# Kernel tuning notes

Measured on AMD Instinct MI355X. Metric: run time of the kernel, lower is better.

Reference implementation:

```python
"""Hybrid autoregressive decoder trunk: DEPTH interleaved layers (layer i uses token mixer i mod 3).

Mixers: A = chunked causal gMLP spatial gating, B = LongNet-style dilated causal sliding-window
attention (3 head groups, merged by softmax denominators), C = FoX forgetting attention.
Every layer: macaron half-step SwiGLU FFN -> token mixer (+ 4-head memory cross-attention
in the same combined projection) -> half-step SwiGLU FFN, all with sandwich RMSNorm.

Inputs:  x (BATCH, SEQ, D_MODEL) f32, mem (BATCH, 256, D_MODEL) f32, positions (BATCH, SEQ) int32,
         plus learned parameters (see setup_inputs).
Output:  (BATCH, SEQ, D_MODEL)
"""
import jax, jax.numpy as jnp
from jax import lax

D_MODEL = 1024
BATCH = 8
SEQ = 4096
DEPTH = 4

N_MEM = 256
HEAD_DIM = 64
N_MIX_HEADS = 12
MIX_WIDTH = N_MIX_HEADS * HEAD_DIM
N_MEM_HEADS = 4
MEM_WIDTH = N_MEM_HEADS * HEAD_DIM
D_FF = 2816
CHUNK = 128
BLOCK_Q = 128
ROPE_THETA = 10000.0
DILATED_GROUPS = ((128, 1), (512, 4), (2048, 16))
HEADS_PER_DIL_GROUP = N_MIX_HEADS // len(DILATED_GROUPS)
DIL_OUT_WIDTH = HEADS_PER_DIL_GROUP * HEAD_DIM
RMS_EPS = 1e-6
LN_EPS = 1e-5
NEG_INF = -1e30
ATTN_SCALE = HEAD_DIM ** -0.5
MAX_POS_OFFSET = 1024
N_NORMS = 6

N_A = (DEPTH + 2) // 3
N_B = (DEPTH + 1) // 3
N_C = DEPTH // 3
A_IN = 2 * MIX_WIDTH + MEM_WIDTH
A_OUT = MIX_WIDTH + MEM_WIDTH
B_IN = 3 * MIX_WIDTH + MEM_WIDTH
B_OUT = DIL_OUT_WIDTH + MEM_WIDTH
C_IN = 3 * MIX_WIDTH + N_MIX_HEADS + MEM_WIDTH
C_OUT = MIX_WIDTH + MEM_WIDTH


def rms_norm(x, g):
    xf = x.astype(jnp.float32)
    y = xf * lax.rsqrt(jnp.mean(xf * xf, axis=-1, keepdims=True) + RMS_EPS)
    return (y * g.astype(jnp.float32)).astype(x.dtype)


def layer_norm(x, g):
    xf = x.astype(jnp.float32)
    mu = jnp.mean(xf, axis=-1, keepdims=True)
    var = jnp.mean(jnp.square(xf - mu), axis=-1, keepdims=True)
    return ((xf - mu) * lax.rsqrt(var + LN_EPS) * g.astype(jnp.float32)).astype(x.dtype)


def swiglu_ffn(x, w_gate_up, w_down):
    gate, up = jnp.split(x @ w_gate_up, 2, axis=-1)
    return (jax.nn.silu(gate) * up) @ w_down


def rope_tables(positions):
    inv_freq = ROPE_THETA ** (-jnp.arange(0, HEAD_DIM, 2, dtype=jnp.float32) / HEAD_DIM)
    ang = positions.astype(jnp.float32)[..., None] * inv_freq
    return jnp.cos(ang), jnp.sin(ang)


def apply_rope(t, cos, sin):
    c = cos[:, :, None, :].astype(t.dtype)
    s = sin[:, :, None, :].astype(t.dtype)
    t1, t2 = jnp.split(t, 2, axis=-1)
    return jnp.concatenate([t1 * c - t2 * s, t2 * c + t1 * s], axis=-1)


def memory_attention(q_mem, mem_n, w_mem_kv):
    B, S, _ = q_mem.shape
    k, v = jnp.split(mem_n @ w_mem_kv, 2, axis=-1)
    q = q_mem.reshape(B, S, N_MEM_HEADS, HEAD_DIM)
    k = k.reshape(B, -1, N_MEM_HEADS, HEAD_DIM)
    v = v.reshape(B, -1, N_MEM_HEADS, HEAD_DIM)
    s = jnp.einsum('bqhd,bkhd->bhqk', q, k).astype(jnp.float32) * ATTN_SCALE
    p = jax.nn.softmax(s, axis=-1).astype(v.dtype)
    return jnp.einsum('bhqk,bkhd->bqhd', p, v).reshape(B, S, MEM_WIDTH)


def mixer_a(h, mem_n, w_mem_kv, w_in, spatial_w, spatial_b, v_norm_g, w_out):
    B, S, _ = h.shape
    proj = h @ w_in
    uv, q_mem = proj[..., :2 * MIX_WIDTH], proj[..., 2 * MIX_WIDTH:]
    u, v = jnp.split(jax.nn.gelu(uv), 2, axis=-1)
    v = layer_norm(v, v_norm_g).reshape(B, S // CHUNK, CHUNK, N_MIX_HEADS, HEAD_DIM)
    w_causal = spatial_w * jnp.tril(jnp.ones((CHUNK, CHUNK), spatial_w.dtype))
    mixed = jnp.einsum('gts,bcsgd->bctgd', w_causal, v) + spatial_b.T[None, None, :, :, None]
    gated = u * mixed.reshape(B, S, MIX_WIDTH)
    y = jnp.concatenate([gated, memory_attention(q_mem, mem_n, w_mem_kv)], axis=-1)
    return y @ w_out


def dilated_window_attention(q, k, v, window, dilation):
    '''q,k,v: (B, S, H, Dh), rotary applied. Query t attends to t, t-d, ..., t-window.
    Returns outputs (B, S, H, Dh) and log softmax denominators (B, S, H).'''
    B, S, H, Dh = q.shape
    span = window // dilation
    L = S // dilation
    nb = -(-L // span)
    Lp = nb * span

    def to_blocks(t):
        t = t.reshape(B, L, dilation, H, Dh).transpose(0, 2, 1, 3, 4)
        t = jnp.pad(t, ((0, 0), (0, 0), (0, Lp - L), (0, 0), (0, 0)))
        return t.reshape(B, dilation, nb, span, H, Dh)

    def with_prev(t):
        prev = jnp.pad(t, ((0, 0), (0, 0), (1, 0), (0, 0), (0, 0), (0, 0)))[:, :, :-1]
        return jnp.concatenate([prev, t], axis=3)

    qb = to_blocks(q)
    kk = with_prev(to_blocks(k))
    vv = with_prev(to_blocks(v))
    s = jnp.einsum('brnqhd,brnkhd->brnhqk', qb, kk).astype(jnp.float32) * ATTN_SCALE
    qi = jnp.arange(span)[:, None] + span
    ki = jnp.arange(2 * span)[None, :]
    dist = qi - ki
    band = (dist >= 0) & (dist <= span)
    first = jnp.arange(nb)[:, None, None] == 0
    valid = band[None] & ~(first & (ki < span)[None])
    s = jnp.where(valid[None, None, :, None], s, NEG_INF)
    m = jnp.max(s, axis=-1, keepdims=True)
    p = jnp.exp(s - m)
    denom = jnp.sum(p, axis=-1, keepdims=True)
    out = jnp.einsum('brnhqk,brnkhd->brnqhd', (p / denom).astype(v.dtype), vv)
    lse = (m + jnp.log(denom))[..., 0]
    out = out.reshape(B, dilation, Lp, H, Dh)[:, :, :L].transpose(0, 2, 1, 3, 4).reshape(B, S, H, Dh)
    lse = lse.transpose(0, 1, 2, 4, 3).reshape(B, dilation, Lp, H)[:, :, :L]
    lse = lse.transpose(0, 2, 1, 3).reshape(B, S, H)
    return out, lse


def mixer_b(h, mem_n, w_mem_kv, cos, sin, w_in, w_out):
    B, S, _ = h.shape
    q, k, v, q_mem = jnp.split(h @ w_in, [MIX_WIDTH, 2 * MIX_WIDTH, 3 * MIX_WIDTH], axis=-1)
    q = apply_rope(q.reshape(B, S, N_MIX_HEADS, HEAD_DIM), cos, sin)
    k = apply_rope(k.reshape(B, S, N_MIX_HEADS, HEAD_DIM), cos, sin)
    v = v.reshape(B, S, N_MIX_HEADS, HEAD_DIM)
    outs, lses = [], []
    for g, (window, dilation) in enumerate(DILATED_GROUPS):
        hs = slice(g * HEADS_PER_DIL_GROUP, (g + 1) * HEADS_PER_DIL_GROUP)
        o, l = dilated_window_attention(q[:, :, hs], k[:, :, hs], v[:, :, hs], window, dilation)
        outs.append(o)
        lses.append(l)
    wts = jax.nn.softmax(jnp.stack(lses, axis=0), axis=0)
    merged = jnp.sum(wts[..., None].astype(v.dtype) * jnp.stack(outs, axis=0), axis=0)
    merged = merged.reshape(B, S, DIL_OUT_WIDTH)
    y = jnp.concatenate([merged, memory_attention(q_mem, mem_n, w_mem_kv)], axis=-1)
    return y @ w_out


def forgetting_attention(q, k, v, log_f):
    B, S, H, Dh = q.shape
    c = jnp.cumsum(log_f.astype(jnp.float32), axis=1).transpose(0, 2, 1)
    q_idx = jnp.arange(BLOCK_Q)
    outs = []
    for i in range(S // BLOCK_Q):
        lo, hi = i * BLOCK_Q, (i + 1) * BLOCK_Q
        s = jnp.einsum('bqhd,bkhd->bhqk', q[:, lo:hi], k[:, :hi]).astype(jnp.float32) * ATTN_SCALE
        s = s + c[:, :, lo:hi, None] - c[:, :, None, :hi]
        causal = (lo + q_idx)[:, None] >= jnp.arange(hi)[None, :]
        p = jax.nn.softmax(jnp.where(causal, s, NEG_INF), axis=-1).astype(v.dtype)
        outs.append(jnp.einsum('bhqk,bkhd->bqhd', p, v[:, :hi]))
    return jnp.concatenate(outs, axis=1)


def mixer_c(h, mem_n, w_mem_kv, w_in, forget_bias, w_out):
    B, S, _ = h.shape
    q, k, v, f_logit, q_mem = jnp.split(
        h @ w_in, [MIX_WIDTH, 2 * MIX_WIDTH, 3 * MIX_WIDTH, 3 * MIX_WIDTH + N_MIX_HEADS], axis=-1)
    log_f = jax.nn.log_sigmoid(f_logit.astype(jnp.float32) + forget_bias.astype(jnp.float32))
    heads = lambda t: t.reshape(B, S, N_MIX_HEADS, HEAD_DIM)
    att = forgetting_attention(heads(q), heads(k), heads(v), log_f).reshape(B, S, MIX_WIDTH)
    y = jnp.concatenate([att, memory_attention(q_mem, mem_n, w_mem_kv)], axis=-1)
    return y @ w_out


def setup_inputs(seed: int = 0) -> dict:
    key = jax.random.key(seed)
    ks = jax.random.split(key, 20)
    f32 = jnp.float32

    def dense(k, shape, fan_in):
        return jax.random.normal(k, shape, f32) * fan_in ** -0.5

    def gain(k, shape):
        return 1.0 + 0.02 * jax.random.normal(k, shape, f32)

    x = jax.random.normal(ks[0], (BATCH, SEQ, D_MODEL), f32)
    mem = jax.random.normal(ks[1], (BATCH, N_MEM, D_MODEL), f32)
    offset = jax.random.randint(ks[2], (BATCH, 1), 0, MAX_POS_OFFSET, dtype=jnp.int32)
    positions = (offset + jnp.arange(SEQ, dtype=jnp.int32)[None, :]).astype(jnp.int32)
    return {
        'x': x,
        'mem': mem,
        'positions': positions,
        'norm_g': gain(ks[3], (DEPTH, N_NORMS, D_MODEL)),
        'mem_norm_g': gain(ks[4], (DEPTH, D_MODEL)),
        'w_mem_kv': dense(ks[5], (DEPTH, D_MODEL, 2 * MEM_WIDTH), D_MODEL),
        'ffn_w_gate_up': dense(ks[6], (DEPTH, 2, D_MODEL, 2 * D_FF), D_MODEL),
        'ffn_w_down': dense(ks[7], (DEPTH, 2, D_FF, D_MODEL), D_FF),
        'a_w_in': dense(ks[8], (N_A, D_MODEL, A_IN), D_MODEL),
        'a_spatial_w': dense(ks[9], (N_A, N_MIX_HEADS, CHUNK, CHUNK), CHUNK),
        'a_spatial_b': gain(ks[10], (N_A, N_MIX_HEADS, CHUNK)),
        'a_v_norm_g': gain(ks[11], (N_A, MIX_WIDTH)),
        'a_w_out': dense(ks[12], (N_A, A_OUT, D_MODEL), A_OUT),
        'b_w_in': dense(ks[13], (N_B, D_MODEL, B_IN), D_MODEL),
        'b_w_out': dense(ks[14], (N_B, B_OUT, D_MODEL), B_OUT),
        'c_w_in': dense(ks[15], (N_C, D_MODEL, C_IN), D_MODEL),
        'c_forget_bias': jax.random.uniform(ks[16], (N_C, N_MIX_HEADS), f32, 1.0, 5.0),
        'c_w_out': dense(ks[17], (N_C, C_OUT, D_MODEL), C_OUT),
    }


def reference(x, mem, positions, norm_g, mem_norm_g, w_mem_kv, ffn_w_gate_up, ffn_w_down,
              a_w_in, a_spatial_w, a_spatial_b, a_v_norm_g, a_w_out,
              b_w_in, b_w_out, c_w_in, c_forget_bias, c_w_out):
    cos, sin = rope_tables(positions)
    for i in range(DEPTH):
        kind, j = i % 3, i // 3
        g = norm_g[i]
        x = x + 0.5 * rms_norm(swiglu_ffn(rms_norm(x, g[0]), ffn_w_gate_up[i, 0], ffn_w_down[i, 0]), g[1])
        h = rms_norm(x, g[2])
        mem_n = rms_norm(mem, mem_norm_g[i])
        if kind == 0:
            y = mixer_a(h, mem_n, w_mem_kv[i], a_w_in[j], a_spatial_w[j], a_spatial_b[j],
                        a_v_norm_g[j], a_w_out[j])
        elif kind == 1:
            y = mixer_b(h, mem_n, w_mem_kv[i], cos, sin, b_w_in[j], b_w_out[j])
        else:
            y = mixer_c(h, mem_n, w_mem_kv[i], c_w_in[j], c_forget_bias[j], c_w_out[j])
        x = x + rms_norm(y, g[3])
        x = x + 0.5 * rms_norm(swiglu_ffn(rms_norm(x, g[4]), ffn_w_gate_up[i, 1], ffn_w_down[i, 1]), g[5])
    return x
```

## Files before the change

kernel.hip:

```cpp
#include <hip/hip_runtime.h>
#include <hip/hip_cooperative_groups.h>
#include <cstdio>
#include <cstdint>
namespace cg = cooperative_groups;
#define DI __device__ __forceinline__
DI unsigned pk2(float lo, float hi) { typedef float f2_t __attribute__((ext_vector_type(2))); typedef __bf16 b2_t __attribute__((ext_vector_type(2))); f2_t v = {lo, hi}; b2_t b = __builtin_convertvector(v, b2_t); return __builtin_bit_cast(unsigned, b); }
DI float bflo(unsigned w) { return __uint_as_float(w << 16); }
DI float bfhi(unsigned w) { return __uint_as_float(w & 0xffff0000u); }
namespace pg8 {
#define PG8_LAS __attribute__((address_space(3)))
typedef unsigned short bf16_t;
typedef short bf16x8 __attribute__((ext_vector_type(8)));
typedef float f32x4 __attribute__((ext_vector_type(4)));
typedef unsigned u32x4 __attribute__((ext_vector_type(4)));
constexpr int BM = 256, BK = 64, HALF = 128, HTB = HALF * BK * 2  , STAGE_BYTES = 8 * HTB, NXCD = 8, WGM = 8;

__host__ __device__ __forceinline__ int lds_byte(int r, int c) { const int st = (r >> 4) * 2 + (c >> 5), rr = r & 15, cc = c & 31, ob = rr * 64 + cc * 2; return st * 1024 + (ob ^ (((ob >> 9) & 1) << 5)); }
__host__ __device__ __forceinline__ void stage_rc(int b, int& R, int& C) { const int st = b / 1024, sb = b % 1024, swz = sb ^ (((sb >> 9) & 1) << 5); R = (st >> 1) * 16 + swz / 64; C = (st & 1) * 32 + (swz % 64) / 2; }
__host__ __device__ __forceinline__ int perm32(int rho) { const int n = rho >> 4, i = rho & 15; return 8 * (i >> 2) + 4 * n + (i & 3); }

struct Unit { int pm, pn; };
struct Gemm { const bf16_t* A; const bf16_t* Bt; int M, N, K; };

struct StaticOrder {
// ... 131 lines not shown
    unsigned voffA[2], voffB[2];
#pragma unroll
    for (int i = 0; i < 2; ++i) { int R, C; stage_rc(tid * 16 + i * 8192, R, C); const int Rb = Epi::PERM ? ((R & ~31) + perm32(R & 31)) : R;
        voffA[i] = (unsigned)(R * K + C) * 2u; voffB[i] = (unsigned)(Rb * K + C) * 2u; }
    const size_t kstep = (size_t)(BK * 2);
    const size_t hstep = (size_t)HALF * K * 2;
    const size_t tstep = 2 * hstep;
    const unsigned ldsw = (unsigned)wid * 1024u;
    const int aoff = lds_byte(wr * 64 + fr, fq * 8), boff = lds_byte(wc * 32 + fr, fq * 8);
#define PG8_SA(b, h) (((b) * 2 + (h)) * HTB)
#define PG8_SB(b, h) ((4 + (b) * 2 + (h)) * HTB)
#define PG8_STAGE(bufoff, gbase, voff) do { _Pragma("unroll") for (int _i = 0; _i < 2; ++_i) \
        __builtin_amdgcn_global_load_lds((const unsigned*)((const char*)(gbase) + (voff)[_i]), (PG8_LAS unsigned*)(lds + (bufoff) + ldsw + _i * 8192), 16, 0, 0); } while (0)
#define PG8_LDA(dst, b, h) do { _Pragma("unroll") for (int m = 0; m < 4; ++m) _Pragma("unroll") for (int k = 0; k < 2; ++k) dst[m][k] = *(const PG8_LAS bf16x8*)(lds + PG8_SA(b, h) + aoff + m * 2048 + k * 1024); } while (0)
#define PG8_LDB(dst, b, h) do { _Pragma("unroll") for (int n = 0; n < 2; ++n) _Pragma("unroll") for (int k = 0; k < 2; ++k) dst[n][k] = *(const PG8_LAS bf16x8*)(lds + PG8_SB(b, h) + boff + n * 2048 + k * 1024); } while (0)
#define PG8_MMA(ai, bj, At, Bt) do { __builtin_amdgcn_s_setprio(1); _Pragma("unroll") for (int m = 0; m < 4; ++m) _Pragma("unroll") for (int n = 0; n < 2; ++n) _Pragma("unroll") for (int k = 0; k < 2; ++k) \
        acc[ai][bj][m][n] = __builtin_amdgcn_mfma_f32_16x16x32_bf16(Bt[n][k], At[m][k], acc[ai][bj][m][n], 0, 0, 0); __builtin_amdgcn_s_setprio(0); } while (0)
#define PG8_WAIT_V(n) asm volatile("s_waitcnt vmcnt(" #n ")" ::: "memory")
#define PG8_WAIT_L(n) asm volatile("s_waitcnt lgkmcnt(" #n ")" ::: "memory")
#define PG8_BAR __builtin_amdgcn_s_barrier()
#define PG8_SCHED __builtin_amdgcn_sched_barrier(0)
    Unit cur, nxt; int ui = 0;
    if (!S.next(0, cur)) return;
    f32x4 acc[2][2][4][2];
#pragma unroll
    for (int a = 0; a < 2; ++a)
#pragma unroll
        for (int b = 0; b < 2; ++b)
#pragma unroll
            for (int m = 0; m < 4; ++m)
#pragma unroll
                for (int n = 0; n < 2; ++n) acc[a][b][m][n] = (f32x4){0.f, 0.f, 0.f, 0.f};
    bf16x8 At[4][2], B0[2][2], B1[2][2];
    const char* cA = (const char*)g.A + (size_t)cur.pm * tstep; const char* cB = (const char*)g.Bt + (size_t)cur.pn * tstep;
    S.a_ready(cur);
    if constexpr (SP2) {
        PG8_STAGE(PG8_SB(0, 0), cB, voffB); PG8_STAGE(PG8_SB(0, 1), cB + hstep, voffB); PG8_STAGE(PG8_SA(0, 0), cA, voffA); PG8_STAGE(PG8_SA(0, 1), cA + hstep, voffA);
        if (wr == 1) PG8_BAR;
        PG8_WAIT_V(2); PG8_BAR;
        PG8_STAGE(PG8_SB(1, 0), cB + kstep, voffB); PG8_STAGE(PG8_SA(1, 0), cA + kstep, voffA); PG8_STAGE(PG8_SB(1, 1), cB + hstep + kstep, voffB);
        PG8_WAIT_V(6); PG8_BAR;
    } else {
        PG8_STAGE(PG8_SB(0, 0), cB, voffB); PG8_STAGE(PG8_SA(0, 0), cA, voffA); PG8_STAGE(PG8_SB(0, 1), cB + hstep, voffB); PG8_STAGE(PG8_SA(0, 1), cA + hstep, voffA);
        if (wr == 1) PG8_BAR;
        PG8_WAIT_V(4); PG8_BAR;
        PG8_STAGE(PG8_SB(1, 0), cB + kstep, voffB); PG8_STAGE(PG8_SA(1, 0), cA + kstep, voffA); PG8_STAGE(PG8_SB(1, 1), cB + hstep + kstep, voffB);
        PG8_WAIT_V(6); PG8_BAR;
    }
    for (;;) {
        const bool has_next = S.next(ui + 1, nxt);
        const char* nA = has_next ? (const char*)g.A + (size_t)nxt.pm * tstep : cA; const char* nB = has_next ? (const char*)g.Bt + (size_t)nxt.pn * tstep : cB;
        for (int t = 0; t < nt; t += 2) {
            const bool last = (t == nt - 2);
            const char* a1 = cA + (size_t)(t + 1) * kstep;
            const char* a2 = last ? nA : cA + (size_t)(t + 2) * kstep; const char* b2 = last ? nB : cB + (size_t)(t + 2) * kstep;
            const char* a3 = a2 + kstep; const char* b3 = b2 + kstep;
            if (last && has_next) S.a_ready(nxt);
            if constexpr (SP2) {
            PG8_LDB(B0, 0, 0); PG8_LDB(B1, 0, 1); PG8_SCHED; PG8_LDA(At, 0, 0); PG8_STAGE(PG8_SA(1, 1), a1 + hstep, voffA);
            PG8_WAIT_V(8); PG8_WAIT_L(0); PG8_BAR; PG8_MMA(0, 0, At, B0); PG8_MMA(0, 1, At, B1); PG8_BAR; PG8_SCHED;
            PG8_LDA(At, 0, 1); PG8_STAGE(PG8_SB(0, 0), b2, voffB); PG8_STAGE(PG8_SB(0, 1), b2 + hstep, voffB); PG8_STAGE(PG8_SA(0, 0), a2, voffA);
            PG8_WAIT_V(8); PG8_WAIT_L(0); PG8_BAR; PG8_MMA(1, 0, At, B0); PG8_MMA(1, 1, At, B1); PG8_BAR; PG8_SCHED;
            PG8_LDB(B0, 1, 0); PG8_LDB(B1, 1, 1); PG8_SCHED; PG8_LDA(At, 1, 0); PG8_STAGE(PG8_SA(0, 1), a2 + hstep, voffA);
            PG8_WAIT_V(8); PG8_WAIT_L(0); PG8_BAR; PG8_MMA(0, 0, At, B0); PG8_MMA(0, 1, At, B1); PG8_BAR; PG8_SCHED;
            PG8_LDA(At, 1, 1); PG8_STAGE(PG8_SB(1, 0), b3, voffB); PG8_STAGE(PG8_SB(1, 1), b3 + hstep, voffB); PG8_STAGE(PG8_SA(1, 0), a3, voffA);
            PG8_WAIT_V(8); PG8_WAIT_L(0); PG8_BAR; PG8_MMA(1, 0, At, B0); PG8_MMA(1, 1, At, B1); PG8_BAR; PG8_SCHED;
            } else {
            PG8_LDB(B0, 0, 0); PG8_SCHED; PG8_LDA(At, 0, 0); PG8_STAGE(PG8_SA(1, 1), a1 + hstep, voffA);
            PG8_WAIT_L(8); PG8_BAR; PG8_WAIT_L(0); PG8_MMA(0, 0, At, B0); PG8_BAR; PG8_SCHED;
            PG8_LDB(B1, 0, 1); PG8_STAGE(PG8_SB(0, 0), b2, voffB);
            PG8_BAR; PG8_WAIT_L(0); PG8_MMA(0, 1, At, B1); PG8_BAR;
            PG8_LDA(At, 0, 1); PG8_STAGE(PG8_SA(0, 0), a2, voffA);
            PG8_BAR; PG8_WAIT_L(0); PG8_MMA(1, 0, At, B0); PG8_BAR; PG8_SCHED;
            PG8_STAGE(PG8_SB(0, 1), b2 + hstep, voffB);
            PG8_WAIT_V(6); PG8_BAR; PG8_MMA(1, 1, At, B1); PG8_BAR;
            PG8_LDB(B0, 1, 0); PG8_SCHED; PG8_LDA(At, 1, 0); PG8_STAGE(PG8_SA(0, 1), a2 + hstep, voffA);
            PG8_WAIT_L(8); PG8_BAR; PG8_WAIT_L(0); PG8_MMA(0, 0, At, B0); PG8_BAR; PG8_SCHED;
            PG8_LDB(B1, 1, 1); PG8_STAGE(PG8_SB(1, 0), b3, voffB);
            PG8_BAR; PG8_WAIT_L(0); PG8_MMA(0, 1, At, B1); PG8_BAR;
            PG8_LDA(At, 1, 1); PG8_STAGE(PG8_SA(1, 0), a3, voffA);
            PG8_BAR; PG8_WAIT_L(0); PG8_MMA(1, 0, At, B0); PG8_BAR; PG8_SCHED;
            PG8_STAGE(PG8_SB(1, 1), b3 + hstep, voffB);
            PG8_WAIT_V(6); PG8_BAR; PG8_MMA(1, 1, At, B1); PG8_BAR;
            }
        }
        if constexpr (ALIGN_EPI) { if (wr == 0) PG8_BAR; }
        if constexpr (!Epi::AFTER_DRAIN) { E(acc, cur, wr, wc, fr, fq); S.done(cur); }
        if (!has_next) break;
#pragma unroll
        for (int a = 0; a < 2; ++a)
#pragma unroll
            for (int b = 0; b < 2; ++b)
#pragma unroll
                for (int m = 0; m < 4; ++m)
#pragma unroll
                    for (int n = 0; n < 2; ++n) acc[a][b][m][n] = (f32x4){0.f, 0.f, 0.f, 0.f};
        cur = nxt; cA = nA; cB = nB; ++ui;
        if constexpr (ALIGN_EPI) { if (wr == 1) PG8_BAR; }
    }
    PG8_WAIT_V(0);
    if constexpr (!ALIGN_EPI) { if (wr == 0) PG8_BAR; }
    PG8_BAR;
    if constexpr (Epi::AFTER_DRAIN) { E.fused(acc, cur, wr, wc, fr, fq, lds, wid, lane); S.done(cur); }
#undef PG8_SA
#undef PG8_SB
#undef PG8_STAGE
#undef PG8_LDA
#undef PG8_LDB
#undef PG8_MMA
#undef PG8_WAIT_V
#undef PG8_WAIT_L
#undef PG8_BAR
#undef PG8_SCHED
}
}
#define LAS __attribute__((address_space(3)))
typedef unsigned short bf16;
typedef float f32x4 __attribute__((ext_vector_type(4)));
typedef float f32x16 __attribute__((ext_vector_type(16)));
typedef unsigned u32x4 __attribute__((ext_vector_type(4)));
typedef unsigned u32x2 __attribute__((ext_vector_type(2)));
typedef short bf16x8 __attribute__((ext_vector_type(8)));
typedef short s16x4 __attribute__((ext_vector_type(4)));
constexpr int NB = 8, SEQ = 4096, D = 1024, M = NB * SEQ, FF = 2816, NGU = 2 * FF, NMEM = 256, DEPTH = 4;
constexpr float RMS_EPS = 1e-6f, LN_EPS = 1e-5f, LOG2E = 1.4426950408889634f, LN2 = 0.6931471805599453f;
constexpr float C2 = 0.125f * LOG2E;
constexpr size_t MiB = 1u << 20;
constexpr size_t WS_WGU = 1 * MiB;
constexpr size_t WS_WD = WS_WGU + 88 * MiB;
constexpr size_t WS_WINA = WS_WD + 44 * MiB;
constexpr size_t WS_WINB = WS_WINA + 7 * MiB;
constexpr size_t WS_WINC = WS_WINB + 5 * MiB;
constexpr size_t WS_WOUTA = WS_WINC + 6 * MiB;
constexpr size_t WS_WOUTB = WS_WOUTA + 4 * MiB;
constexpr size_t WS_WOUTC = WS_WOUTB + 1 * MiB;
constexpr size_t WS_WMKV = WS_WOUTC + 2 * MiB;
constexpr size_t WS_SW = WS_WMKV + 4 * MiB;
constexpr size_t WS_MEMN = WS_SW + 1 * MiB;
constexpr size_t WS_MKV = WS_MEMN + 16 * MiB;
constexpr size_t WS_RC = WS_MKV + 8 * MiB;
constexpr size_t WS_RS = WS_RC + 4 * MiB;
constexpr size_t WS_SSP = WS_RS + 4 * MiB;
constexpr size_t WS_VST = WS_SSP + 2 * MiB;
constexpr size_t WS_LOGF = WS_VST + 3 * MiB;
constexpr size_t WS_NEGC = WS_LOGF + 2 * MiB;
constexpr size_t WS_LSE = WS_NEGC + 2 * MiB;
constexpr size_t WS_XN = WS_LSE + 2 * MiB;
constexpr size_t WS_Y = WS_XN + 64 * MiB;
constexpr size_t WS_YO = WS_Y + 64 * MiB;
constexpr size_t WS_OB = WS_YO + 64 * MiB;
constexpr size_t WS_HP = WS_OB + 48 * MiB;
constexpr size_t WS_END = WS_HP + 176 * MiB;
constexpr int LDS_BYTES = 147456;

struct Args { const void* in[18]; float* out; unsigned char* ws; int ph_lo, ph_hi; };

DI const void* launder_s(const void* p) { asm volatile("" : "+s"(p)); return p; }
DI float wave_sum(float v) {
#pragma unroll
    for (int o = 1; o < 64; o <<= 1) v += __shfl_xor(v, o);
    return v;
}
DI int src_col(int mode, int n) {
    if (mode == 1) { const int t = n >> 8, j = n & 255; return j < 128 ? 128 * t + j : FF + 128 * t + (j - 128); }
    if (mode == 2) { if (n >= 1536) return n; const int t = n >> 8, j = n & 255, half = j >> 7, p = j & 127, hd = p >> 5, d = p & 31; return 256 * t + hd * 64 + half * 32 + d; }
    if (mode == 3) { if (n < 2304) return n; if (n < 2560) return n + 12; if (n < 2572) return n - 2560 + 2304; return -1; }
    return n;
}
DI void transpose_item(const float* W, int K, int Nsrc, bf16* WT, int Nout, int mode, LAS float* scr, int item, int lane) {
    const int nblk = Nout / 32, kb = item / nblk, nb = item % nblk, k0 = 64 * kb, n0 = 32 * nb;
    const int sc = src_col(mode, n0 + (lane & 31));
#pragma unroll 8
    for (int i = 0; i < 32; ++i) { const int kk = 2 * i + (lane >> 5); scr[kk * 33 + (lane & 31)] = sc >= 0 ? W[(size_t)(k0 + kk) * Nsrc + sc] : 0.f; }
    asm volatile("s_waitcnt lgkmcnt(0)" ::: "memory");
    const int c = lane & 7;
#pragma unroll
    for (int j = 0; j < 4; ++j) { const int n = (lane >> 3) + 8 * j; const LAS float* s = scr + (8 * c) * 33 + n;
        u32x4 o; o.x = pk2(s[0 * 33], s[1 * 33]); o.y = pk2(s[2 * 33], s[3 * 33]); o.z = pk2(s[4 * 33], s[5 * 33]); o.w = pk2(s[6 * 33], s[7 * 33]);
        *(u32x4*)(WT + (size_t)(n0 + n) * K + k0 + 8 * c) = o; }
    asm volatile("s_waitcnt lgkmcnt(0)" ::: "memory");
}
DI void rms_store(const f32x4 (&v)[4], const float* g, bf16* orow, int lane) {
    float s2 = 0.f;
#pragma unroll
    for (int j = 0; j < 4; ++j) s2 += (v[j][0] * v[j][0] + v[j][1] * v[j][1]) + (v[j][2] * v[j][2] + v[j][3] * v[j][3]);
    const float rs = 1.0f / sqrtf(wave_sum(s2) * (1.0f / D) + RMS_EPS);
#pragma unroll
    for (int j = 0; j < 4; ++j) { const f32x4 gg = *(const f32x4*)(g + 4 * lane + 256 * j); const f32x4 o = v[j] * rs * gg;
        u32x2 w; w.x = pk2(o[0], o[1]); w.y = pk2(o[2], o[3]); *(u32x2*)(orow + 4 * lane + 256 * j) = w; }
}
DI void norm_pass(const float* xin, const bf16* yo, const float* ssp, const float* gpost, float scale, float* xout, const float* gnext, bf16* xn, int gw, int ngw, int lane) {
    for (int row = gw; row < M; row += ngw) {
        f32x4 v[4];
#pragma unroll
        for (int j = 0; j < 4; ++j) v[j] = *(const f32x4*)(xin + (size_t)row * D + 4 * lane + 256 * j);
        const float part = lane < 16 ? ssp[(size_t)row * 16 + lane] : 0.f;
        const float r = scale / sqrtf(wave_sum(part) * (1.0f / D) + RMS_EPS);
#pragma unroll
        for (int j = 0; j < 4; ++j) { const u32x2 y = *(const u32x2*)(yo + (size_t)row * D + 4 * lane + 256 * j); const f32x4 gg = *(const f32x4*)(gpost + 4 * lane + 256 * j);
            f32x4 yy; yy[0] = bflo(y.x); yy[1] = bfhi(y.x); yy[2] = bflo(y.y); yy[3] = bfhi(y.y);
            v[j] = v[j] + yy * r * gg; *(f32x4*)(xout + (size_t)row * D + 4 * lane + 256 * j) = v[j]; }
        if (gnext) rms_store(v, gnext, xn + (size_t)row * D, lane);
    }
}
#define MFMA32(a, b, c) __builtin_amdgcn_mfma_f32_32x32x16_bf16((a), (b), (c), 0, 0, 0)
constexpr int TROW = 144;
constexpr int TB = 64 * TROW;
DI s16x4 trd(const LAS unsigned char* p) { return __builtin_bit_cast(s16x4, __builtin_amdgcn_ds_read_tr16_b64_v4i16((LAS s16x4*)p)); }
DI bf16x8 vfrag(const LAS unsigned char* p) { const s16x4 lo = trd(p), hi = trd(p + 8 * TROW); return __builtin_shufflevector(lo, hi, 0, 1, 2, 3, 4, 5, 6, 7); }
template <int S> DI bf16x8 packp(const f32x16& x) { u32x4 w; w.x = pk2(x[8 * S], x[8 * S + 1]); w.y = pk2(x[8 * S + 2], x[8 * S + 3]); w.z = pk2(x[8 * S + 4], x[8 * S + 5]); w.w = pk2(x[8 * S + 6], x[8 * S + 7]); return __builtin_bit_cast(bf16x8, w); }
struct AttnJob { const bf16* Q; const bf16* K; const bf16* V; bf16* O; float* lse; const float* kbias; long qs, ks, vs, os, ls; int kt_lo, kt_hi, mode, q_off; };
DI void attn_unit(const AttnJob& J, LAS unsigned char* lds, int tid, int wid, int lane) {
    const int r = lane & 31, h = lane >> 5;
    bf16x8 qr[4];
    { const bf16* qp = J.Q + (long)(32 * wid + r) * J.qs + 8 * h;
#pragma unroll
      for (int ds = 0; ds < 4; ++ds) qr[ds] = *(const bf16x8*)(qp + 16 * ds); }
    float m = -1e30f, l = 0.f; f32x16 o0, o1;
#pragma unroll
    for (int i = 0; i < 16; ++i) { o0[i] = 0.f; o1[i] = 0.f; }
    const int qa0 = J.q_off + 32 * wid, qa = qa0 + r;
    const int srow = tid >> 3, sch = tid & 7;
    const bf16* kp = J.K + (long)srow * J.ks + 8 * sch; const bf16* vp = J.V + (long)srow * J.vs + 8 * sch;
    const int voff = (4 * h + ((lane & 15) >> 2)) * TROW + ((lane >> 4) & 1) * 32 + (lane & 3) * 8;
    u32x4 kreg = *(const u32x4*)(kp + (long)J.kt_lo * 64 * J.ks), vreg = *(const u32x4*)(vp + (long)J.kt_lo * 64 * J.vs);
    int cur = 0;
    for (int kt = J.kt_lo; kt < J.kt_hi; ++kt) {
        LAS unsigned char* kb = lds + cur * TB; LAS unsigned char* vb = lds + 2 * TB + cur * TB;
        *(LAS u32x4*)(kb + srow * TROW + sch * 16) = kreg; *(LAS u32x4*)(vb + srow * TROW + sch * 16) = vreg;
        __syncthreads();
        if (kt + 1 < J.kt_hi) { kreg = *(const u32x4*)(kp + (long)(kt + 1) * 64 * J.ks); vreg = *(const u32x4*)(vp + (long)(kt + 1) * 64 * J.vs); }
        const int k0 = 64 * kt;
        bool skip = false, need_mask = false;
        if (J.mode == 1) { skip = k0 > qa0 + 31; need_mask = k0 + 63 > qa0; }
        else if (J.mode == 2) { skip = (k0 > qa0 + 31) || (k0 + 63 < qa0 - 128); need_mask = !((k0 + 63 <= qa0) && (qa0 + 31 - k0 <= 128)); }
        if (!skip) {
            f32x16 p0, p1;
#pragma unroll
            for (int i = 0; i < 16; ++i) { p0[i] = 0.f; p1[i] = 0.f; }
#pragma unroll
            for (int ds = 0; ds < 4; ++ds) { const bf16x8 a0 = *(const LAS bf16x8*)(kb + r * TROW + 32 * ds + 16 * h), a1 = *(const LAS bf16x8*)(kb + (32 + r) * TROW + 32 * ds + 16 * h);
                p0 = MFMA32(a0, qr[ds], p0); p1 = MFMA32(a1, qr[ds], p1); }
#pragma unroll
            for (int g = 0; g < 4; ++g) { f32x4 b0 = {0.f, 0.f, 0.f, 0.f}, b1 = {0.f, 0.f, 0.f, 0.f};
                if (J.kbias) { b0 = *(const f32x4*)(J.kbias + k0 + 8 * g + 4 * h); b1 = *(const f32x4*)(J.kbias + k0 + 32 + 8 * g + 4 * h); }
#pragma unroll
                for (int j = 0; j < 4; ++j) { p0[4 * g + j] = __builtin_fmaf(p0[4 * g + j], C2, b0[j]); p1[4 * g + j] = __builtin_fmaf(p1[4 * g + j], C2, b1[j]); } }
            if (need_mask) {
#pragma unroll
                for (int i = 0; i < 16; ++i) { const int ka = k0 + (i & 3) + 8 * (i >> 2) + 4 * h, kb2 = ka + 32;
                    const bool bad0 = J.mode == 1 ? (ka > qa) : (ka > qa || qa - ka > 128), bad1 = J.mode == 1 ? (kb2 > qa) : (kb2 > qa || qa - kb2 > 128);
                    if (bad0) p0[i] = -INFINITY; if (bad1) p1[i] = -INFINITY; } }
            float mx = fmaxf(p0[0], p1[0]);
#pragma unroll
            for (int i = 1; i < 16; ++i) mx = fmaxf(mx, fmaxf(p0[i], p1[i]));
            mx = fmaxf(mx, __shfl_xor(mx, 32));
            const float mn = fmaxf(m, mx), alpha = __builtin_amdgcn_exp2f(m - mn); m = mn;
            float ps = 0.f;
#pragma unroll
            for (int i = 0; i < 16; ++i) { p0[i] = __builtin_amdgcn_exp2f(p0[i] - mn); p1[i] = __builtin_amdgcn_exp2f(p1[i] - mn); ps += p0[i] + p1[i]; }
            l = l * alpha + ps;
#pragma unroll
            for (int i = 0; i < 16; ++i) { o0[i] *= alpha; o1[i] *= alpha; }
            const LAS unsigned char* vl = vb + voff;
            { const bf16x8 b = packp<0>(p0); o0 = MFMA32(vfrag(vl), b, o0); o1 = MFMA32(vfrag(vl + 64), b, o1); }
            { const bf16x8 b = packp<1>(p0); o0 = MFMA32(vfrag(vl + 16 * TROW), b, o0); o1 = MFMA32(vfrag(vl + 16 * TROW + 64), b, o1); }
            { const bf16x8 b = packp<0>(p1); o0 = MFMA32(vfrag(vl + 32 * TROW), b, o0); o1 = MFMA32(vfrag(vl + 32 * TROW + 64), b, o1); }
            { const bf16x8 b = packp<1>(p1); o0 = MFMA32(vfrag(vl + 48 * TROW), b, o0); o1 = MFMA32(vfrag(vl + 48 * TROW + 64), b, o1); }
        }
        cur ^= 1;
    }
    l += __shfl_xor(l, 32);
    const float inv = 1.0f / l;
    bf16* op = J.O + (long)(32 * wid + r) * J.os + 4 * h;
#pragma unroll
    for (int g = 0; g < 4; ++g) { u32x2 w0, w1; w0.x = pk2(o0[4 * g] * inv, o0[4 * g + 1] * inv); w0.y = pk2(o0[4 * g + 2] * inv, o0[4 * g + 3] * inv);
        w1.x = pk2(o1[4 * g] * inv, o1[4 * g + 1] * inv); w1.y = pk2(o1[4 * g + 2] * inv, o1[4 * g + 3] * inv);
        *(u32x2*)(op + 8 * g) = w0; *(u32x2*)(op + 32 + 8 * g) = w1; }
    if (J.lse && h == 0) J.lse[(long)(32 * wid + r) * J.ls] = (m + __builtin_amdgcn_logf(l)) * LN2;
    __syncthreads();
}
DI AttnJob mem_job(int u, const bf16* P, int ldp, int qmoff, const bf16* mkv, bf16* Y, int ldy, int yoff) {
    const int b = u >> 6, mh = (u >> 4) & 3, qb = u & 15; AttnJob J;
    J.Q = P + (size_t)(b * SEQ + 256 * qb) * ldp + qmoff + mh * 64; J.qs = ldp;
    J.K = mkv + (size_t)(b * NMEM) * 512 + mh * 64; J.ks = 512; J.V = J.K + 256; J.vs = 512;
    J.O = Y + (size_t)(b * SEQ + 256 * qb) * ldy + yoff + mh * 64; J.os = ldy; J.lse = nullptr; J.ls = 0; J.kbias = nullptr;
    J.kt_lo = 0; J.kt_hi = 4; J.mode = 0; J.q_off = 0; return J;
}
DI void gmlp_unit(int b, int cp, int g, const bf16* P, const float* vst, const float* vg, const bf16* SWj, const float* sb, bf16* Y, LAS unsigned char* lds, int tid, int wid, int lane) {
    typedef float f32x2 __attribute__((ext_vector_type(2)));
    const int R0 = b * SEQ + cp * 256; const int r = lane & 31, h = lane >> 5;
    LAS f32x2* st = (LAS f32x2*)(lds + 256 * TROW);
    if (tid < 256) { const float* p = vst + (size_t)(R0 + tid) * 24; float s1 = 0.f, s2 = 0.f;
#pragma unroll
        for (int k = 0; k < 6; ++k) { const f32x4 t = *(const f32x4*)(p + 4 * k); s1 += t[0] + t[2]; s2 += t[1] + t[3]; }
        const float mean = s1 * (1.0f / 768.0f), var = s2 * (1.0f / 768.0f) - mean * mean; st[tid] = (f32x2){mean, 1.0f / sqrtf(var + LN_EPS)}; }
    __syncthreads();
#pragma unroll
    for (int k = 0; k < 4; ++k) { const int item = tid + 512 * k, row = item >> 3, ch = item & 7;
        const u32x4 raw = *(const u32x4*)(P + (size_t)(R0 + row) * 1792 + 768 + g * 64 + 8 * ch); const f32x2 ms = st[row];
        const f32x4 g0 = *(const f32x4*)(vg + g * 64 + 8 * ch), g1 = *(const f32x4*)(vg + g * 64 + 8 * ch + 4);
        u32x4 w; w.x = pk2((bflo(raw.x) - ms.x) * ms.y * g0[0], (bfhi(raw.x) - ms.x) * ms.y * g0[1]); w.y = pk2((bflo(raw.y) - ms.x) * ms.y * g0[2], (bfhi(raw.y) - ms.x) * ms.y * g0[3]);
        w.z = pk2((bflo(raw.z) - ms.x) * ms.y * g1[0], (bfhi(raw.z) - ms.x) * ms.y * g1[1]); w.w = pk2((bflo(raw.w) - ms.x) * ms.y * g1[2], (bfhi(raw.w) - ms.x) * ms.y * g1[3]);
        *(LAS u32x4*)(lds + row * TROW + ch * 16) = w; }
    __syncthreads();
    const int cl = wid >> 2, tb = wid & 3, t = 32 * tb + r;
    f32x16 o0, o1;
#pragma unroll
    for (int i = 0; i < 16; ++i) { o0[i] = 0.f; o1[i] = 0.f; }
    const bf16* wrow = SWj + ((size_t)g * 128 + t) * 128;
    const int voff = (4 * h + ((lane & 15) >> 2)) * TROW + ((lane >> 4) & 1) * 32 + (lane & 3) * 8;
    const int nsteps = 2 * (tb + 1);
    for (int s = 0; s < nsteps; ++s) {
        const s16x4 lo = *(const s16x4*)(wrow + 16 * s + 4 * h), hi = *(const s16x4*)(wrow + 16 * s + 8 + 4 * h);
        const bf16x8 bfr = __builtin_shufflevector(lo, hi, 0, 1, 2, 3, 4, 5, 6, 7);
        const LAS unsigned char* vl = lds + (128 * cl + 16 * s) * TROW + voff;
        o0 = MFMA32(vfrag(vl), bfr, o0); o1 = MFMA32(vfrag(vl + 64), bfr, o1);
    }
    const size_t row = (size_t)R0 + 128 * cl + t; const float bias = sb[g * 128 + t];
    const bf16* up = P + row * 1792 + g * 64 + 4 * h; bf16* yp = Y + row * 1024 + g * 64 + 4 * h;
#pragma unroll
    for (int q = 0; q < 4; ++q) { const u32x2 u0 = *(const u32x2*)(up + 8 * q), u1 = *(const u32x2*)(up + 32 + 8 * q); u32x2 w0, w1;
        w0.x = pk2((o0[4 * q] + bias) * bflo(u0.x), (o0[4 * q + 1] + bias) * bfhi(u0.x)); w0.y = pk2((o0[4 * q + 2] + bias) * bflo(u0.y), (o0[4 * q + 3] + bias) * bfhi(u0.y));
        w1.x = pk2((o1[4 * q] + bias) * bflo(u1.x), (o1[4 * q + 1] + bias) * bfhi(u1.x)); w1.y = pk2((o1[4 * q + 2] + bias) * bflo(u1.y), (o1[4 * q + 3] + bias) * bfhi(u1.y));
        *(u32x2*)(yp + 8 * q) = w0; *(u32x2*)(yp + 32 + 8 * q) = w1; }
    __syncthreads();
}
__global__ void __launch_bounds__(512, 2) mega_fwd(Args a) {
    extern __shared__ __attribute__((aligned(16))) unsigned char lds_raw[];
    LAS unsigned char* lds = (LAS unsigned char*)lds_raw;
    cg::grid_group grid = cg::this_grid();
#define INP(T, k) ((const T*)launder_s(a.in[k]))
#define x_in INP(float, 0)
#define mem INP(float, 1)
#define pos INP(int, 2)
#define norm_g INP(float, 3)
#define mem_g INP(float, 4)
#define xres ((float*)launder_s(a.out))
#define WSP(T, off) ((T*)(wsb + (off)))
#define WGU WSP(bf16, WS_WGU)
#define WD WSP(bf16, WS_WD)
#define WINA WSP(bf16, WS_WINA)
#define WINB WSP(bf16, WS_WINB)
#define WINC WSP(bf16, WS_WINC)
#define WOUTA WSP(bf16, WS_WOUTA)
#define WOUTB WSP(bf16, WS_WOUTB)
#define WOUTC WSP(bf16, WS_WOUTC)
#define WMKV WSP(bf16, WS_WMKV)
#define SW WSP(bf16, WS_SW)
#define MEMN WSP(bf16, WS_MEMN)
#define MKV WSP(bf16, WS_MKV)
#define RC WSP(float, WS_RC)
#define RS WSP(float, WS_RS)
#define SSP WSP(float, WS_SSP)
#define VST WSP(float, WS_VST)
#define LOGF WSP(float, WS_LOGF)
#define NEGC WSP(float, WS_NEGC)
#define LSE WSP(float, WS_LSE)
#define XN WSP(bf16, WS_XN)
#define Y WSP(bf16, WS_Y)
#define YO WSP(bf16, WS_YO)
#define OB WSP(bf16, WS_OB)
#define HP WSP(bf16, WS_HP)
    const int ph_end = a.ph_hi < 1 + 12 * DEPTH ? a.ph_hi : 1 + 12 * DEPTH;
    for (int ph = a.ph_lo; ph < ph_end; ++ph) {
        int tid = threadIdx.x; asm volatile("" : "+v"(tid));
        const int lane = tid & 63, wid = __builtin_amdgcn_readfirstlane(tid >> 6);
        int G = gridDim.x, bx = blockIdx.x; asm volatile("" : "+s"(G), "+s"(bx));
        const int gw = bx * 8 + wid, ngw = G * 8;
        unsigned char* wsb = a.ws; asm volatile("" : "+s"(wsb));
        const int layer = ph == 0 ? 0 : (ph - 1) / 12, slot = ph == 0 ? -1 : (ph - 1) % 12, kind = layer % 3, jx = layer / 3;
        if ((slot == 4 && kind != 2) || (slot == 6 && kind != 1)) continue;
        const int f = slot >= 9 ? 1 : 0;
        if (ph == 0) {
            LAS float* scr = (LAS float*)(lds + wid * 16384);
            int base = 0;
            for (int j = 0; j < 28; ++j) {
                const float* W; bf16* WT; int K, Nsrc, Nout, mode = 0;
                if (j < 8) { W = INP(float, 6) + (size_t)j * D * NGU; WT = WGU + (size_t)j * NGU * D; K = D; Nsrc = NGU; Nout = NGU; mode = 1; }
                else if (j < 16) { W = INP(float, 7) + (size_t)(j - 8) * FF * D; WT = WD + (size_t)(j - 8) * D * FF; K = FF; Nsrc = D; Nout = D; }
                else if (j < 18) { W = INP(float, 8) + (size_t)(j - 16) * D * 1792; WT = WINA + (size_t)(j - 16) * 1792 * D; K = D; Nsrc = 1792; Nout = 1792; }
                else if (j == 18) { W = INP(float, 13); WT = WINB; K = D; Nsrc = 2560; Nout = 2560; mode = 2; }
                else if (j == 19) { W = INP(float, 15); WT = WINC; K = D; Nsrc = 2572; Nout = 2816; mode = 3; }
                else if (j < 22) { W = INP(float, 12) + (size_t)(j - 20) * D * D; WT = WOUTA + (size_t)(j - 20) * D * D; K = D; Nsrc = D; Nout = D; }
                else if (j == 22) { W = INP(float, 14); WT = WOUTB; K = 512; Nsrc = D; Nout = D; }
                else if (j == 23) { W = INP(float, 17); WT = WOUTC; K = D; Nsrc = D; Nout = D; }
                else { W = INP(float, 5) + (size_t)(j - 24) * D * 512; WT = WMKV + (size_t)(j - 24) * 512 * D; K = D; Nsrc = 512; Nout = 512; }
                const int nitems = (K / 64) * (Nout / 32);
                for (int it = (gw + ngw - (base % ngw)) % ngw; it < nitems; it += ngw) transpose_item(W, K, Nsrc, WT, Nout, mode, scr, it, lane);
                base += nitems;
            }
            { const float* sw = INP(float, 9); const int n = 2 * 12 * 128 * 128;
              for (int i = bx * 512 + tid; i < n; i += G * 512) { const int t = (i >> 7) & 127, s = i & 127; const float v = s <= t ? sw[i] : 0.f; SW[i] = (bf16)(pk2(v, 0.f) & 0xffffu); } }
            for (int i = bx * 512 + tid; i < M * 32; i += G * 512) { const int row = i >> 5, k = i & 31; const float inv = powf(10000.0f, -(float)(2 * k) / 64.0f); const float ang = (float)pos[row] * inv; RC[i] = cosf(ang); RS[i] = sinf(ang); }
            for (int row = gw; row < NB * NMEM; row += ngw) { f32x4 v[4];
#pragma unroll
                for (int j = 0; j < 4; ++j) v[j] = *(const f32x4*)(mem + (size_t)row * D + 4 * lane + 256 * j);
                for (int l = 0; l < DEPTH; ++l) rms_store(v, mem_g + l * D, MEMN + ((size_t)l * NB * NMEM + row) * D, lane); }
            for (int row = gw; row < M; row += ngw) { f32x4 v[4];
#pragma unroll
                for (int j = 0; j < 4; ++j) v[j] = *(const f32x4*)(x_in + (size_t)row * D + 4 * lane + 256 * j);
                rms_store(v, norm_g, XN + (size_t)row * D, lane); }
        } else if (slot == 0 || slot == 9) {
            if (ph == 1) { pg8::Gemm g{MEMN, WMKV, DEPTH * NB * NMEM, DEPTH * 512, D}; pg8::MemKvOrder S{G, bx}; pg8::EpiPlain E{MKV, 512, 2};
                pg8::gemm_phase<pg8::EpiPlain, pg8::MemKvOrder, true, true>(lds, g, S, E, tid); }
            pg8::Gemm g{XN, WGU + (size_t)(layer * 2 + f) * NGU * D, M, NGU, D}; pg8::StaticOrder S; S.init(M, NGU, G, bx); pg8::EpiSwiglu E{HP, FF};
            pg8::gemm_phase<pg8::EpiSwiglu, pg8::StaticOrder, true, true>(lds, g, S, E, tid);
        } else if (slot == 1 || slot == 10 || slot == 7) {
            pg8::Gemm g;
            if (slot == 7) { g.A = Y; g.Bt = kind == 0 ? WOUTA + (size_t)jx * D * D : (kind == 1 ? WOUTB : WOUTC); g.K = kind == 1 ? 512 : D; }
            else { g.A = HP; g.Bt = WD + (size_t)(layer * 2 + f) * D * FF; g.K = FF; }
            g.M = M; g.N = D;
            pg8::StaticOrder S; S.init(M, D, G, bx); pg8::EpiYss E{YO, SSP};
            pg8::gemm_phase<pg8::EpiYss, pg8::StaticOrder, true, true>(lds, g, S, E, tid);
        } else if (slot == 2 || slot == 11 || slot == 8) {
            const float* g6 = norm_g + (size_t)layer * 6 * D;
            if (slot == 8) norm_pass(xres, YO, SSP, g6 + 3 * D, 1.0f, xres, g6 + 4 * D, XN, gw, ngw, lane);
            else { const float* xin = ph == 3 ? x_in : xres; const float* gnext = slot == 2 ? g6 + 2 * D : (layer + 1 < DEPTH ? g6 + 6 * D : nullptr);
                norm_pass(xin, YO, SSP, g6 + (slot == 2 ? 1 : 5) * D, 0.5f, xres, gnext, XN, gw, ngw, lane); }
        } else if (slot == 3) {
            if (kind == 0) { pg8::Gemm g{XN, WINA + (size_t)jx * 1792 * D, M, 1792, D}; pg8::StaticOrder S; S.init(M, 1792, G, bx); pg8::EpiInA E{HP, VST};
                pg8::gemm_phase<pg8::EpiInA, pg8::StaticOrder, true, true>(lds, g, S, E, tid); }
            else if (kind == 1) { pg8::Gemm g{XN, WINB, M, 2560, D}; pg8::StaticOrder S; S.init(M, 2560, G, bx); pg8::EpiInB E{HP, RC, RS};
                pg8::gemm_phase<pg8::EpiInB, pg8::StaticOrder, true, true>(lds, g, S, E, tid); }
            else { pg8::Gemm g{XN, WINC, M, 2816, D}; pg8::StaticOrder S; S.init(M, 2816, G, bx); pg8::EpiInC E{HP, LOGF, INP(float, 16)};
                pg8::gemm_phase<pg8::EpiInC, pg8::StaticOrder, true, true>(lds, g, S, E, tid); }
        } else if (slot == 4) {
            if (gw < NB * 12) { const int b = gw / 12, hh = gw % 12; const float* lf = LOGF + (size_t)b * SEQ * 12 + hh; float s = 0.f;
                for (int t = 0; t < 64; ++t) s += lf[(size_t)(64 * lane + t) * 12];
                float inc = s;
#pragma unroll
                for (int o = 1; o < 64; o <<= 1) { const float t = __shfl_up(inc, o); if (lane >= o) inc += t; }
                float run = inc - s;
                for (int t = 0; t < 64; ++t) { run += lf[(size_t)(64 * lane + t) * 12]; NEGC[(size_t)gw * SEQ + 64 * lane + t] = -run * LOG2E; } }
        } else if (slot == 5) {
            const bf16* mkv = MKV + (size_t)layer * NB * NMEM * 512;
            if (kind == 0) {
                for (int u = bx; u < 2048; u += G) {
                    if (u < 1536) { const int b = u / 192, rem = u % 192; gmlp_unit(b, rem / 12, rem % 12, HP, VST, INP(float, 11) + jx * 768, SW + (size_t)jx * 12 * 128 * 128, INP(float, 10) + jx * 12 * 128, Y, lds, tid, wid, lane); }
                    else { const AttnJob J = mem_job(u - 1536, HP, 1792, 1536, mkv, Y, 1024, 768); attn_unit(J, lds, tid, wid, lane); }
                }
            } else if (kind == 1) {
                for (int u = bx; u < 2048; u += G) {
                    AttnJob J;
                    if (u < 1536) { const int b = u / 192, rem = u % 192, hd = rem >> 4, w16 = rem & 15, grp = hd >> 2, dil = 1 << (2 * grp), upr = 16 >> (2 * grp), res = w16 / upr, mm = w16 % upr;
                        const size_t brow = (size_t)b * SEQ + res;
                        J.Q = HP + (brow + (size_t)256 * mm * dil) * 2560 + hd * 64; J.qs = (long)dil * 2560;
                        J.K = HP + brow * 2560 + 768 + hd * 64; J.ks = (long)dil * 2560; J.V = J.K + 768; J.vs = J.ks;
                        J.O = OB + (brow + (size_t)256 * mm * dil) * 768 + hd * 64; J.os = (long)dil * 768;
                        J.lse = LSE + (brow + (size_t)256 * mm * dil) * 12 + hd; J.ls = (long)dil * 12; J.kbias = nullptr;
                        J.kt_lo = mm == 0 ? 0 : 4 * mm - 2; J.kt_hi = 4 * mm + 4; J.mode = 2; J.q_off = 256 * mm; }
                    else J = mem_job(u - 1536, HP, 2560, 2304, mkv, Y, 512, 256);
                    attn_unit(J, lds, tid, wid, lane);
                }
            } else {
                for (int p = bx; p < 768 * 2 + 512; p += G) {
                    AttnJob J;
                    if (p < 1536) { const int pr = p % 768, k = p / 768, bh = pr >> 3, s = pr & 7, b = bh / 12, hh = bh % 12, qb = k == 0 ? s : 15 - s;
                        J.Q = HP + ((size_t)b * SEQ + 256 * qb) * 2560 + hh * 64; J.qs = 2560; J.K = HP + (size_t)b * SEQ * 2560 + 768 + hh * 64; J.ks = 2560; J.V = J.K + 768; J.vs = 2560;
                        J.O = Y + ((size_t)b * SEQ + 256 * qb) * 1024 + hh * 64; J.os = 1024; J.lse = nullptr; J.ls = 0; J.kbias = NEGC + (size_t)bh * SEQ;
                        J.kt_lo = 0; J.kt_hi = 4 * qb + 4; J.mode = 1; J.q_off = 256 * qb; }
                    else J = mem_job(p - 1536, HP, 2560, 2304, mkv, Y, 1024, 768);
                    attn_unit(J, lds, tid, wid, lane);
                }
            }
        } else if (slot == 6) {
            for (int i = bx * 512 + tid; i < M * 32; i += G * 512) { const int row = i >> 5, hg = (i >> 3) & 3, ch = i & 7;
                const float l0 = LSE[(size_t)row * 12 + hg], l1 = LSE[(size_t)row * 12 + 4 + hg], l2 = LSE[(size_t)row * 12 + 8 + hg];
                const float mx = fmaxf(l0, fmaxf(l1, l2)); float w0 = expf(l0 - mx), w1 = expf(l1 - mx), w2 = expf(l2 - mx); const float inv = 1.0f / (w0 + w1 + w2); w0 *= inv; w1 *= inv; w2 *= inv;
                const u32x4 a0 = *(const u32x4*)(OB + (size_t)row * 768 + hg * 64 + 8 * ch), a1 = *(const u32x4*)(OB + (size_t)row * 768 + (4 + hg) * 64 + 8 * ch), a2 = *(const u32x4*)(OB + (size_t)row * 768 + (8 + hg) * 64 + 8 * ch);
                u32x4 o;
                o.x = pk2(w0 * bflo(a0.x) + w1 * bflo(a1.x) + w2 * bflo(a2.x), w0 * bfhi(a0.x) + w1 * bfhi(a1.x) + w2 * bfhi(a2.x));
                o.y = pk2(w0 * bflo(a0.y) + w1 * bflo(a1.y) + w2 * bflo(a2.y), w0 * bfhi(a0.y) + w1 * bfhi(a1.y) + w2 * bfhi(a2.y));
                o.z = pk2(w0 * bflo(a0.z) + w1 * bflo(a1.z) + w2 * bflo(a2.z), w0 * bfhi(a0.z) + w1 * bfhi(a1.z) + w2 * bfhi(a2.z));
                o.w = pk2(w0 * bflo(a0.w) + w1 * bflo(a1.w) + w2 * bflo(a2.w), w0 * bfhi(a0.w) + w1 * bfhi(a1.w) + w2 * bfhi(a2.w));
                *(u32x4*)(Y + (size_t)row * 512 + hg * 64 + 8 * ch) = o; }
        }
        if (ph + 1 < ph_end) grid.sync();
    }
}

extern "C" void kernel_launch(void* const* d_in, const int* in_sizes, int n_in, void* d_out, int out_size, void* d_ws, size_t ws_size, hipStream_t stream) {
    static int grid = 0;
    if (grid == 0) {
        if (n_in != 18 || out_size != M * D || ws_size < WS_END) { fprintf(stderr, "kernel_launch: unexpected problem: n_in %d out %d ws %zu (need %zu)\n", n_in, out_size, ws_size, (size_t)WS_END); grid = -1; return; }
        int dev = 0, cus = 0, per_cu = 0;
        hipGetDevice(&dev); hipDeviceGetAttribute(&cus, hipDeviceAttributeMultiprocessorCount, dev);
        if (hipFuncSetAttribute((const void*)mega_fwd, hipFuncAttributeMaxDynamicSharedMemorySize, LDS_BYTES) != hipSuccess) { fprintf(stderr, "kernel_launch: hipFuncSetAttribute failed\n"); grid = -1; return; }
        if (hipOccupancyMaxActiveBlocksPerMultiprocessor(&per_cu, (const void*)mega_fwd, 512, LDS_BYTES) != hipSuccess || per_cu < 1) { fprintf(stderr, "kernel_launch: occupancy query says %d\n", per_cu); per_cu = 1; }
        (void)hipGetLastError();
        grid = cus * 1;
    }
    if (grid < 0) return;
    Args a{};
    for (int i = 0; i < 18; ++i) a.in[i] = d_in[i];
    a.out = (float*)d_out; a.ws = (unsigned char*)d_ws; a.ph_lo = 0; a.ph_hi = 1 + 12 * DEPTH;
    void* args[] = {&a};
    hipError_t e = hipLaunchCooperativeKernel((const void*)mega_fwd, dim3(grid), dim3(512), args, LDS_BYTES, stream);
    if (e != hipSuccess) fprintf(stderr, "cooperative launch failed: %s (grid %d)\n", hipGetErrorString(e), grid);
}
```

Baseline: 8.188 ms.

## Replace cooperative grid.sync with hierarchical per-XCD atomic barrier

Swaps the cooperative-groups grid barrier between phases for a custom two-level barrier. Blocks first count arrivals per XCD, then one leader per XCD joins a top-level counter, which aims to cut cross-die atomic traffic and barrier latency. The first phase still uses grid.sync so arrival counts can settle. A memset of the workspace control region is added before each launch, and the spin loops carry timeout fallbacks, which adds fragility in exchange.

```diff
diff --git a/kernel.hip b/kernel.hip
--- a/kernel.hip
+++ b/kernel.hip
@@ -307,6 +307,8 @@
 constexpr size_t WS_HP = WS_OB + 48 * MiB;
 constexpr size_t WS_END = WS_HP + 176 * MiB;
 constexpr int LDS_BYTES = 147456;
+constexpr int MISC_OFF = 131072 + 320;
+constexpr size_t WS_BAR = 65536, CTL_ZERO_BYTES = 1 * MiB;
 
 struct Args { const void* in[18]; float* out; unsigned char* ws; int ph_lo, ph_hi; };
 
@@ -481,10 +483,82 @@
         *(u32x2*)(yp + 8 * q) = w0; *(u32x2*)(yp + 32 + 8 * q) = w1; }
     __syncthreads();
 }
+#define XB_TMO      128
+#define XB_XCNT(j)  (256  + 64 * (j))
+#define XB_XSUB(j)  (1280 + 64 * (j))
+#define XB_XGEN(j)  (2304 + 64 * (j))
+#define XB_TOP      3328
+#define XB_TOPGEN   3392
+#define XCD_BAR_WORDS 3456
+#define XB_SPIN_CAP (1u << 18)
+
+__device__ __forceinline__ unsigned xb_ld(unsigned* p)              { return __hip_atomic_load(p, __ATOMIC_RELAXED, __HIP_MEMORY_SCOPE_AGENT); }
+__device__ __forceinline__ unsigned xb_add(unsigned* p, unsigned v) { return __hip_atomic_fetch_add(p, v, __ATOMIC_RELAXED, __HIP_MEMORY_SCOPE_AGENT); }
+__device__ __forceinline__ unsigned xb_xcc_id() { return (unsigned)__builtin_amdgcn_s_getreg((3 << 11) | 20) & 0xFu; }
+#define XB_SPIN(cond, bar) do { unsigned _sp = 0; while (cond) { __builtin_amdgcn_s_sleep(1); \
+    if ((++_sp & 255u) == 0u) { if (xb_ld(&(bar)[XB_TMO])) break; if (_sp > XB_SPIN_CAP) { atomicAdd(&(bar)[XB_TMO], 1u); break; } } } } while (0)
+
+struct XcdBarrier {
+    unsigned* bar; unsigned x;
+    volatile LAS unsigned* st;
+};
+
+__device__ __forceinline__ XcdBarrier xcd_barrier_post(unsigned* bar, volatile LAS unsigned* st) {
+    XcdBarrier b; b.bar = bar; b.x = xb_xcc_id(); b.st = st;
+    if (threadIdx.x == 0) (void)xb_add(&bar[XB_XCNT(b.x)], 1u);
+    return b;
+}
+__device__ __forceinline__ void xcd_barrier_complete(unsigned* bar, unsigned x, unsigned& nloc, unsigned& nx) {
+    const unsigned G = gridDim.x * gridDim.y * gridDim.z;
+    unsigned sum, cnt, mine, sp = 0u;
+    for (;;) {
+        sum = 0u; cnt = 0u; mine = 0u;
+#pragma unroll
+        for (unsigned j = 0; j < 16; ++j) { const unsigned c = xb_ld(&bar[XB_XCNT(j)]); sum += c; cnt += (c > 0u) ? 1u : 0u; mine = (j == x) ? c : mine; }
+        if (sum == G) break;
+        __builtin_amdgcn_s_sleep(1);
+        if ((++sp & 255u) == 0u) { if (xb_ld(&bar[XB_TMO])) break; if (sp > XB_SPIN_CAP) { atomicAdd(&bar[XB_TMO], 1u); break; } }
+    }
+    nloc = mine > 0u ? mine : 1u; nx = cnt > 0u ? cnt : 1u;
+}
+
+__device__ __forceinline__ void xcd_barrier(const XcdBarrier& b) {
+    asm volatile("s_waitcnt vmcnt(0)" ::: "memory");
+    __syncthreads();
+    if (threadIdx.x == 0) {
+        unsigned* bar = b.bar;
+        __builtin_amdgcn_s_waitcnt(0);
+        unsigned nloc = b.st[0], nx = b.st[1];
+        if (nloc == 0u) { xcd_barrier_complete(bar, b.x, nloc, nx); b.st[0] = nloc; b.st[1] = nx; }
+        const unsigned old = xb_add(&bar[XB_XSUB(b.x)], 1u);
+        const unsigned gen = old / nloc;
+        if (old + 1u == (gen + 1u) * nloc) {
+            __builtin_amdgcn_fence(__ATOMIC_RELEASE, "agent");
+            asm volatile("s_waitcnt vmcnt(0)" ::: "memory");
+            const unsigned og = xb_add(&bar[XB_TOP], 1u);
+            const unsigned tg = og / nx;
+            if (og + 1u == (tg + 1u) * nx) xb_add(&bar[XB_TOPGEN], 1u);
+            else XB_SPIN(xb_ld(&bar[XB_TOPGEN]) == tg, bar);
+            __builtin_amdgcn_fence(__ATOMIC_ACQUIRE, "agent");
+            xb_add(&bar[XB_XGEN(b.x)], 1u);
+            asm volatile("s_waitcnt vmcnt(0)" ::: "memory");
+        } else {
+            XB_SPIN(xb_ld(&bar[XB_XGEN(b.x)]) == gen, bar);
+            __builtin_amdgcn_fence(__ATOMIC_ACQUIRE, "agent");
+            asm volatile("s_waitcnt vmcnt(0)" ::: "memory");
+        }
+    }
+    __syncthreads();
+}
+
 __global__ void __launch_bounds__(512, 2) mega_fwd(Args a) {
     extern __shared__ __attribute__((aligned(16))) unsigned char lds_raw[];
     LAS unsigned char* lds = (LAS unsigned char*)lds_raw;
     cg::grid_group grid = cg::this_grid();
+    volatile LAS unsigned* MISC = (volatile LAS unsigned*)(lds + MISC_OFF);
+    if (threadIdx.x < 32) MISC[threadIdx.x] = 0u;
+    __syncthreads();
+    const XcdBarrier bar = xcd_barrier_post((unsigned*)(a.ws + WS_BAR), MISC + 8);
 #define INP(T, k) ((const T*)launder_s(a.in[k]))
 #define x_in INP(float, 0)
 #define mem INP(float, 1)
@@ -631,7 +705,7 @@
                 o.w = pk2(w0 * bflo(a0.w) + w1 * bflo(a1.w) + w2 * bflo(a2.w), w0 * bfhi(a0.w) + w1 * bfhi(a1.w) + w2 * bfhi(a2.w));
                 *(u32x4*)(Y + (size_t)row * 512 + hg * 64 + 8 * ch) = o; }
         }
-        if (ph + 1 < ph_end) grid.sync();
+        if (ph + 1 < ph_end) { if (ph == a.ph_lo) grid.sync(); else xcd_barrier(bar); }
     }
 }
 
@@ -647,6 +721,7 @@
         grid = cus * 1;
     }
     if (grid < 0) return;
+    if (hipMemsetAsync(d_ws, 0, CTL_ZERO_BYTES, stream) != hipSuccess) { fprintf(stderr, "kernel_launch: memset failed\n"); return; }
     Args a{};
     for (int i = 0; i < 18; ++i) a.in[i] = d_in[i];
     a.out = (float*)d_out; a.ws = (unsigned char*)d_ws; a.ph_lo = 0; a.ph_hi = 1 + 12 * DEPTH;
```

Measured after the change: 7.462 ms. 1.1x faster.
